# Kernel tuning notes

Hardware: AMD Instinct MI355X
Metric: run time of the kernel (lower is better)

## Reference

```python
"""One inference step (1 layer) of a hybrid streaming encoder with parallel head groups.

Layer (pre-norm, plain residual):
  h = RMSNorm(x)
  [gB | gC | xA | xL | gL] = h @ w_in          (one combined input projection, D_IN columns)
  mixer A (short gated conv, 512 ch):  outA = gB * conv3_causal(gC * xA)
  mixer B (RG-LRU, 512 ch, 8 heads):   outB = RG_LRU(conv4_causal(xL) + b) * gelu(gL)
  x = x + concat([outA, outB]) @ w_out          (one output projection)
  x = x + relu(RMSNorm(x) @ w_up)^2 @ w_down   (squared-ReLU MLP, 4*D_MODEL hidden)
final RMSNorm.

Inputs:
  x_prompt        (BATCH, SEQ, D_MODEL)       first frames of new streams (positions 0..SEQ-1)
  x_sample        (DEC_BATCH, DEC_SEQ, D_MODEL) next frames of running streams
  state_conv_a    (DEPTH, DEC_BATCH, 2, D_CONV)  last 2 conv inputs (gC*xA) of mixer A
  state_lru_conv  (DEPTH, DEC_BATCH, 3, D_LRU)   last 3 conv inputs (xL) of mixer B
  state_lru_h     (DEPTH, DEC_BATCH, D_LRU)      RG-LRU hidden state
  weights (leading DEPTH axis except the final norm gain).
Outputs (tuple):
  y_prompt            (BATCH, SEQ, D_MODEL)
  y_sample            (DEC_BATCH, DEC_SEQ, D_MODEL)
  new_conv_a_prompt   (DEPTH, BATCH, 2, D_CONV)
  new_lru_conv_prompt (DEPTH, BATCH, 3, D_LRU)
  new_lru_h_prompt    (DEPTH, BATCH, D_LRU)
  new_conv_a_sample   (DEPTH, DEC_BATCH, 2, D_CONV)
  new_lru_conv_sample (DEPTH, DEC_BATCH, 3, D_LRU)
  new_lru_h_sample    (DEPTH, DEC_BATCH, D_LRU)
"""
import jax, jax.numpy as jnp
from jax import lax

D_MODEL = 1024
BATCH = 4
SEQ = 4096
DEPTH = 1
DEC_BATCH = 32
DEC_SEQ = 64

D_CONV = 512
D_LRU = 512
D_MIX = D_CONV + D_LRU
N_LRU_HEADS = 8
LRU_HEAD_DIM = D_LRU // N_LRU_HEADS
CONV_A_WIDTH = 3
LRU_CONV_WIDTH = 4
LRU_C = 8.0
D_FF = 4 * D_MODEL
D_IN = 3 * D_CONV + 2 * D_LRU
EPS = 1e-6


def rms_norm(x, g):
    xf = x.astype(jnp.float32)
    y = xf * lax.rsqrt(jnp.mean(xf * xf, axis=-1, keepdims=True) + EPS)
    return (y * g.astype(jnp.float32)).astype(x.dtype)


def causal_depthwise_conv(x, buf, w):
    """x: (B,T,C), buf: (B,width-1,C) previous inputs, w: (width,C). Returns (y, new_buf)."""
    width = w.shape[0]
    t_len = x.shape[1]
    xp = jnp.concatenate([buf.astype(x.dtype), x], axis=1)
    y = xp[:, 0:t_len] * w[0]
    for k in range(1, width):
        y = y + xp[:, k:k + t_len] * w[k]
    return y, xp[:, t_len:]


def rg_lru(x, h0, wa, ba, wx, bx, a_param, reset_first):
    """Real-gated linear recurrent unit. x: (B,T,D_LRU), h0: (B,D_LRU)."""
    b_sz, t_len, _ = x.shape
    xh = x.reshape(b_sz, t_len, N_LRU_HEADS, LRU_HEAD_DIM)
    r = jax.nn.sigmoid(jnp.einsum("bthi,hij->bthj", xh, wa) + ba).reshape(b_sz, t_len, D_LRU)
    i = jax.nn.sigmoid(jnp.einsum("bthi,hij->bthj", xh, wx) + bx).reshape(b_sz, t_len, D_LRU)
    log_a = -LRU_C * r.astype(jnp.float32) * jax.nn.softplus(a_param.astype(jnp.float32))
    a = jnp.exp(log_a)
    mult = jnp.sqrt(-jnp.expm1(2.0 * log_a))
    if reset_first:
        mult = mult.at[:, 0].set(1.0)
    b = mult * (i * x).astype(jnp.float32)

    def step(h, ab):
        a_t, b_t = ab
        h = a_t * h + b_t
        return h, h

    h_last, hs = lax.scan(step, h0.astype(jnp.float32),
                          (jnp.swapaxes(a, 0, 1), jnp.swapaxes(b, 0, 1)))
    return jnp.swapaxes(hs, 0, 1).astype(x.dtype), h_last


def hybrid_layer(x, conv_a_buf, lru_buf, h0, reset_first, norm1_g, w_in, conv_a_w,
                 lru_conv_w, lru_conv_b, lru_wa, lru_ba, lru_wx, lru_bx, lru_a_param,
                 w_out, norm2_g, w_up, w_down):
    hn = rms_norm(x, norm1_g)
    proj = hn @ w_in
    g_b, g_c, x_a, x_l, g_l = jnp.split(
        proj, [D_CONV, 2 * D_CONV, 3 * D_CONV, 3 * D_CONV + D_LRU], axis=-1)
    c_a, new_conv_a = causal_depthwise_conv(g_c * x_a, conv_a_buf, conv_a_w)
    out_a = g_b * c_a
    c_l, new_lru_buf = causal_depthwise_conv(x_l, lru_buf, lru_conv_w)
    h_seq, h_last = rg_lru(c_l + lru_conv_b, h0, lru_wa, lru_ba, lru_wx, lru_bx,
                           lru_a_param, reset_first)
    out_b = h_seq * jax.nn.gelu(g_l)
    x = x + jnp.concatenate([out_a, out_b], axis=-1) @ w_out
    hm = rms_norm(x, norm2_g)
    x = x + jnp.square(jax.nn.relu(hm @ w_up)) @ w_down
    return x, new_conv_a, new_lru_buf, h_last


def setup_inputs(seed: int = 0) -> dict:
    key = jax.random.key(seed)
    ks = jax.random.split(key, 24)
    f32 = jnp.float32
    nrm = lambda k, s, scale: (jax.random.normal(k, s, f32) * scale)
    r0 = jax.random.uniform(ks[13], (DEPTH, D_LRU), f32, 0.9, 0.999)
    return {
        "x_prompt": nrm(ks[0], (BATCH, SEQ, D_MODEL), 1.0),
        "x_sample": nrm(ks[1], (DEC_BATCH, DEC_SEQ, D_MODEL), 1.0),
        "state_conv_a": nrm(ks[2], (DEPTH, DEC_BATCH, CONV_A_WIDTH - 1, D_CONV), 1.0),
        "state_lru_conv": nrm(ks[3], (DEPTH, DEC_BATCH, LRU_CONV_WIDTH - 1, D_LRU), 1.0),
        "state_lru_h": nrm(ks[4], (DEPTH, DEC_BATCH, D_LRU), 0.5),
        "norm1_g": 1.0 + nrm(ks[5], (DEPTH, D_MODEL), 0.02),
        "w_in": nrm(ks[6], (DEPTH, D_MODEL, D_IN), D_MODEL ** -0.5),
        "conv_a_w": nrm(ks[7], (DEPTH, CONV_A_WIDTH, D_CONV), CONV_A_WIDTH ** -0.5),
        "lru_conv_w": nrm(ks[8], (DEPTH, LRU_CONV_WIDTH, D_LRU), LRU_CONV_WIDTH ** -0.5),
        "lru_conv_b": nrm(ks[9], (DEPTH, D_LRU), 0.01),
        "lru_wa": nrm(ks[10], (DEPTH, N_LRU_HEADS, LRU_HEAD_DIM, LRU_HEAD_DIM), LRU_HEAD_DIM ** -0.5),
        "lru_ba": nrm(ks[11], (DEPTH, N_LRU_HEADS, LRU_HEAD_DIM), 0.01),
        "lru_wx": nrm(ks[12], (DEPTH, N_LRU_HEADS, LRU_HEAD_DIM, LRU_HEAD_DIM), LRU_HEAD_DIM ** -0.5),
        "lru_bx": nrm(ks[14], (DEPTH, N_LRU_HEADS, LRU_HEAD_DIM), 0.01),
        "lru_a_param": jnp.log(jnp.expm1(-jnp.log(r0))),
        "w_out": nrm(ks[15], (DEPTH, D_MIX, D_MODEL), D_MIX ** -0.5),
        "norm2_g": 1.0 + nrm(ks[16], (DEPTH, D_MODEL), 0.02),
        "w_up": nrm(ks[17], (DEPTH, D_MODEL, D_FF), D_MODEL ** -0.5),
        "w_down": nrm(ks[18], (DEPTH, D_FF, D_MODEL), D_FF ** -0.5),
        "norm_f_g": 1.0 + nrm(ks[19], (D_MODEL,), 0.02),
    }


def reference(x_prompt, x_sample, state_conv_a, state_lru_conv, state_lru_h,
              norm1_g, w_in, conv_a_w, lru_conv_w, lru_conv_b, lru_wa, lru_ba,
              lru_wx, lru_bx, lru_a_param, w_out, norm2_g, w_up, w_down, norm_f_g):
    n_p = x_prompt.shape[0]
    xp = x_prompt
    xs = x_sample
    pa, pl, ph, sa, sl, sh = [], [], [], [], [], []
    for l in range(DEPTH):
        layer_w = (norm1_g[l], w_in[l], conv_a_w[l], lru_conv_w[l], lru_conv_b[l],
                   lru_wa[l], lru_ba[l], lru_wx[l], lru_bx[l], lru_a_param[l],
                   w_out[l], norm2_g[l], w_up[l], w_down[l])
        zero_a = jnp.zeros((n_p, CONV_A_WIDTH - 1, D_CONV), xp.dtype)
        zero_l = jnp.zeros((n_p, LRU_CONV_WIDTH - 1, D_LRU), xp.dtype)
        zero_h = jnp.zeros((n_p, D_LRU), jnp.float32)
        xp, ca, cl, hl = hybrid_layer(xp, zero_a, zero_l, zero_h, True, *layer_w)
        pa.append(ca); pl.append(cl); ph.append(hl)
        xs, ca, cl, hl = hybrid_layer(xs, state_conv_a[l], state_lru_conv[l],
                                      state_lru_h[l], False, *layer_w)
        sa.append(ca); sl.append(cl); sh.append(hl)
    y_prompt = rms_norm(xp, norm_f_g)
    y_sample = rms_norm(xs, norm_f_g)
    return (y_prompt, y_sample, jnp.stack(pa), jnp.stack(pl), jnp.stack(ph),
            jnp.stack(sa), jnp.stack(sl), jnp.stack(sh))
```

## Files before the change

kernel.hip:

```cpp
#include <hip/hip_runtime.h>
#include <hip/hip_cooperative_groups.h>
#include <cstdio>
#include <cstdint>
namespace cg = cooperative_groups;
#ifndef MK_MODE
#define MK_MODE 2
#endif
namespace pg8 {
#define PG8_LAS __attribute__((address_space(3)))
typedef unsigned short bf16_t;
typedef short bf16x8 __attribute__((ext_vector_type(8)));
typedef float f32x4 __attribute__((ext_vector_type(4)));
typedef unsigned u32x4 __attribute__((ext_vector_type(4)));
constexpr int BM = 256, BK = 64, HALF = 128, HTB = HALF * BK * 2  , STAGE_BYTES = 8 * HTB, NXCD = 8, WGM = 8;

__host__ __device__ __forceinline__ int lds_byte(int r, int c) { const int st = (r >> 4) * 2 + (c >> 5), rr = r & 15, cc = c & 31, ob = rr * 64 + cc * 2; return st * 1024 + (ob ^ (((ob >> 9) & 1) << 5)); }
__host__ __device__ __forceinline__ void stage_rc(int b, int& R, int& C) { const int st = b / 1024, sb = b % 1024, swz = sb ^ (((sb >> 9) & 1) << 5); R = (st >> 1) * 16 + swz / 64; C = (st & 1) * 32 + (swz % 64) / 2; }
__host__ __device__ __forceinline__ int perm32(int rho) { const int n = rho >> 4, i = rho & 15; return 8 * (i >> 2) + 4 * n + (i & 3); }

struct Unit { int pm, pn; };
struct Gemm { const bf16_t* A; const bf16_t* Bt; int M, N, K; };

struct StaticOrder {
    int nM, nN, nwg, G, c;
// ... 304 lines not shown
__device__ __forceinline__ void xcd_barrier(const XcdBarrier& b) {
    asm volatile("s_waitcnt vmcnt(0)" ::: "memory");
    __syncthreads();
    if (threadIdx.x == 0) {
        unsigned* bar = b.bar;
        __builtin_amdgcn_s_waitcnt(0);
        unsigned nloc = b.st[0], nx = b.st[1];
        if (nloc == 0u) { xcd_barrier_complete(bar, b.x, nloc, nx); b.st[0] = nloc; b.st[1] = nx; }
        const unsigned old = xb_add(&bar[XB_XSUB(b.x)], 1u);
        const unsigned gen = old / nloc;
        if (old + 1u == (gen + 1u) * nloc) {
            __builtin_amdgcn_fence(__ATOMIC_RELEASE, "agent");
            asm volatile("s_waitcnt vmcnt(0)" ::: "memory");
            const unsigned og = xb_add(&bar[XB_TOP], 1u);
            const unsigned tg = og / nx;
            if (og + 1u == (tg + 1u) * nx) xb_add(&bar[XB_TOPGEN], 1u);
            else XB_SPIN(xb_ld(&bar[XB_TOPGEN]) == tg, bar);
            __builtin_amdgcn_fence(__ATOMIC_ACQUIRE, "agent");
            xb_add(&bar[XB_XGEN(b.x)], 1u);
            asm volatile("s_waitcnt vmcnt(0)" ::: "memory");
        } else {
            XB_SPIN(xb_ld(&bar[XB_XGEN(b.x)]) == gen, bar);
            __builtin_amdgcn_fence(__ATOMIC_ACQUIRE, "agent");
            asm volatile("s_waitcnt vmcnt(0)" ::: "memory");
        }
    }
    __syncthreads();
}
#endif
struct Args {
    const float* xp; const float* xs; const float* st_ca; const float* st_lc; const float* st_lh; const float* g1; const float* w_in; const float* conv_a_w; const float* lru_conv_w;
    const float* lru_conv_b; const float* lru_wa; const float* lru_ba; const float* lru_wx; const float* lru_bx; const float* lru_a_param; const float* w_out; const float* g2;
    const float* w_up; const float* w_down; const float* gf; float* out; unsigned char* ws; int ph_lo, ph_hi;
};
__device__ __forceinline__ float wave_sum(float v) {
#pragma unroll
    for (int o = 1; o < 64; o <<= 1) v += __shfl_xor(v, o);
    return v;
}
__device__ __forceinline__ void p0_transpose_item(const float* W, const float* g, int K, int N, bf16* WT, LAS float* scr, int item, int lane) {
    const int nblk = N / 32, kb = item / nblk, nb = item % nblk, k0 = 64 * kb, n0 = 32 * nb;
#pragma unroll 8
    for (int i = 0; i < 32; ++i) { const int kk = 2 * i + (lane >> 5); float v = W[(size_t)(k0 + kk) * N + n0 + (lane & 31)]; if (g) v *= g[k0 + kk]; scr[kk * 33 + (lane & 31)] = v; }
    LDS_WAIT(); asm volatile("" ::: "memory");
    const int c = lane & 7;
#pragma unroll
    for (int j = 0; j < 4; ++j) { const int n = (lane >> 3) + 8 * j; const LAS float* s = scr + (8 * c) * 33 + n;
        v4u o; o.x = pk2(s[0 * 33], s[1 * 33]); o.y = pk2(s[2 * 33], s[3 * 33]); o.z = pk2(s[4 * 33], s[5 * 33]); o.w = pk2(s[6 * 33], s[7 * 33]);
        *(GAS v4u*)(WT + (size_t)(n0 + n) * K + k0 + 8 * c) = o; }
    LDS_WAIT(); asm volatile("" ::: "memory");
}
__device__ __forceinline__ void rms_row_bf16(const float* xrow, const float* g, bf16* orow, int lane) {
    const GAS f32x4* xr = (const GAS f32x4*)xrow + lane; const GAS f32x4* gr = (const GAS f32x4*)g + lane;
    f32x4 v[4]; float s = 0.f;
#pragma unroll
    for (int j = 0; j < 4; ++j) { v[j] = xr[64 * j]; s += (v[j].x * v[j].x + v[j].y * v[j].y) + (v[j].z * v[j].z + v[j].w * v[j].w); }
    const float rs = 1.0f / sqrtf(wave_sum(s) * (1.f / D) + EPS);
    GAS v2u* o8 = (GAS v2u*)orow + lane;
#pragma unroll
    for (int j = 0; j < 4; ++j) { const f32x4 gg = gr[64 * j]; v2u w; w.x = pk2(v[j].x * rs * gg.x, v[j].y * rs * gg.y); w.y = pk2(v[j].z * rs * gg.z, v[j].w * rs * gg.w); o8[64 * j] = w; }
}
__device__ __forceinline__ void rms_row_f32_inplace(float* xrow, const float* g, int lane) {
    GAS f32x4* xr = (GAS f32x4*)xrow + lane; const GAS f32x4* gr = (const GAS f32x4*)g + lane;
    f32x4 v[4]; float s = 0.f;
#pragma unroll
    for (int j = 0; j < 4; ++j) { v[j] = xr[64 * j]; s += (v[j].x * v[j].x + v[j].y * v[j].y) + (v[j].z * v[j].z + v[j].w * v[j].w); }
    const float rs = 1.0f / sqrtf(wave_sum(s) * (1.f / D) + EPS);
#pragma unroll
    for (int j = 0; j < 4; ++j) { const f32x4 gg = gr[64 * j]; xr[64 * j] = v[j] * rs * gg; }
}
__device__ __forceinline__ void p0_prologue(const Args& A, LAS unsigned char* lds, int gw, int NGW, int wave, int lane) {
    LAS float* scr = (LAS float*)(lds + RING_OFF + wave * 16384);
    unsigned char* ws = A.ws;
    constexpr int I_IN = (D / 64) * (DIN / 32), I_OUT = (D / 64) * (D / 32), I_UP = (D / 64) * (FF / 32), I_DN = (FF / 64) * (D / 32);
    constexpr int NITEMS = I_IN + I_OUT + I_UP + I_DN;
    for (int it = gw; it < NITEMS; it += NGW) {
        int r = it;
        if (r < I_IN) { p0_transpose_item(A.w_in, nullptr, D, DIN, (bf16*)(ws + WS_WIN), scr, r, lane); continue; } r -= I_IN;
        if (r < I_OUT) { p0_transpose_item(A.w_out, nullptr, D, D, (bf16*)(ws + WS_WOUT), scr, r, lane); continue; } r -= I_OUT;
        if (r < I_UP) { p0_transpose_item(A.w_up, A.g2, D, FF, (bf16*)(ws + WS_WUP), scr, r, lane); continue; } r -= I_UP;
        p0_transpose_item(A.w_down, nullptr, FF, D, (bf16*)(ws + WS_WDN), scr, r, lane);
    }
    for (int idx = gw; idx < 128; idx += NGW) {
        const int hd = idx >> 4, gate = (idx >> 3) & 1, jt = (idx >> 1) & 3, ks = idx & 1, jj = lane & 15, q = lane >> 4;
        const float* W = (gate ? A.lru_wx : A.lru_wa) + hd * 4096 + 16 * jt + jj;
        float v[8];
#pragma unroll
        for (int e = 0; e < 8; ++e) v[e] = W[(32 * ks + 16 * (e >> 2) + 4 * q + (e & 3)) * 64];
        v4u o; o.x = pk2(v[0], v[1]); o.y = pk2(v[2], v[3]); o.z = pk2(v[4], v[5]); o.w = pk2(v[6], v[7]);
        *(GAS v4u*)((bf16*)(ws + WS_GW) + (size_t)idx * 512 + lane * 8) = o;
    }
    if (gw >= NGW - 8) {
        const int hd = NGW - 1 - gw, c = hd * 64 + lane; float* hc = (float*)(ws + WS_HC) + hd * 704 + lane;
#pragma unroll
        for (int k = 0; k < 4; ++k) hc[k * 64] = A.lru_conv_w[k * 512 + c];
        hc[256] = A.lru_conv_b[c]; hc[320] = A.lru_ba[c]; hc[384] = A.lru_bx[c];
        { const float x = A.lru_a_param[c]; hc[448] = x > 20.f ? x : log1pf(expf(x)); }
#pragma unroll
        for (int k = 0; k < 3; ++k) hc[512 + k * 64] = A.conv_a_w[k * 512 + c];
    }
    for (int m = gw; m < M; m += NGW) rms_row_bf16(m < MP ? A.xp + (size_t)m * D : A.xs + (size_t)(m - MP) * D, A.g1, (bf16*)(ws + WS_XN) + (size_t)m * D, lane);
}
typedef __amdgpu_buffer_rsrc_t rsrc_t;
__device__ __forceinline__ f32x4 bld_bf16x4(rsrc_t r, int voff, int soff) { const v2u w = __builtin_amdgcn_raw_buffer_load_b64(r, voff, soff, 0); f32x4 o; o.x = __uint_as_float(w.x << 16); o.y = __uint_as_float(w.x & 0xffff0000u); o.z = __uint_as_float(w.y << 16); o.w = __uint_as_float(w.y & 0xffff0000u); return o; }
__device__ __forceinline__ void bst_bf16x4(rsrc_t r, int voff, int soff, f32x4 v) { v2u w; w.x = pg8::cvt_pk_bf16(v.x, v.y); w.y = pg8::cvt_pk_bf16(v.z, v.w); __builtin_amdgcn_raw_buffer_store_b64(w, r, voff, soff, 0); }
#define MEMFENCE() asm volatile("" ::: "memory")
template <bool FINAL>
__device__ __forceinline__ void mix_item(const Args& A, rsrc_t rP, rsrc_t rM, rsrc_t rC, rsrc_t rS, int ck, int hd, int lane) {
    const int tl = lane & 15, q = lane >> 4;
    const int vg = hd * 16384 + lane * 16, vc = 131072 + hd * 2816 + q * 16, vs = hd * 256 + q * 16;
#define LDC(arr, n) __builtin_bit_cast(f32x4, __builtin_amdgcn_raw_buffer_load_b128(rC, vc, (arr) * 256 + (n) * 64, 0))
#define LDG(gate, jt, ks) __builtin_bit_cast(bf16x8, __builtin_amdgcn_raw_buffer_load_b128(rC, vg, (((gate) * 4 + (jt)) * 2 + (ks)) * 1024, 0))
    const bool is_sample = ck >= NPCHUNK, first = is_sample || ((ck & 63) == 0), lastc = is_sample || ((ck & 63) == 63);
    const int sb = is_sample ? ck - NPCHUNK : ck >> 6;
    const int row0 = ck * 64, cb = hd * 64 + 4 * q;
    const int vb0 = ((row0 + tl) * DIN + cb) * 2, mb0 = ((row0 + tl) * D + cb) * 2;
    f32x4 cl[4][4];
#pragma unroll
    for (int n = 0; n < 4; ++n) {
        const int c = cb + 16 * n;
        const f32x4 w0 = LDC(0, n), w1 = LDC(1, n), w2 = LDC(2, n), w3 = LDC(3, n), bb = LDC(4, n);
#pragma unroll
        for (int m = 0; m < 4; ++m) {
            f32x4 x[4];
#pragma unroll
            for (int k = 0; k < 4; ++k) {
                if (m > 0 || k == 3) x[k] = bld_bf16x4(rP, vb0, ((16 * m - 3 + k) * DIN + 1536 + 16 * n) * 2);
                else { const int tk = tl - 3 + k;
                    if (!first || tk >= 0) x[k] = bld_bf16x4(rP, vb0 - (3 - k) * DIN * 2, (1536 + 16 * n) * 2);
                    else if (is_sample) x[k] = *(const f32x4*)(A.st_lc + (size_t)(sb * 3 + 3 + tk) * 512 + c);
                    else x[k] = (f32x4){0.f, 0.f, 0.f, 0.f}; } }
            cl[m][n] = bb + w0 * x[0] + w1 * x[1] + w2 * x[2] + w3 * x[3];
            if (FINAL && m == 3) { if (lastc && tl >= 13) *(f32x4*)(A.out + (is_sample ? O_LCS : O_LCP) + (size_t)(sb * 3 + tl - 13) * 512 + c) = x[3]; }
        }
        if (n & 1) asm volatile("" : "+v"(cl[0][n - 1]), "+v"(cl[1][n - 1]), "+v"(cl[2][n - 1]), "+v"(cl[3][n - 1]), "+v"(cl[0][n]), "+v"(cl[1][n]), "+v"(cl[2][n]), "+v"(cl[3][n]) :: "memory");
    }
    bf16x8 bfr[4][2];
#pragma unroll
    for (int m = 0; m < 4; ++m)
#pragma unroll
        for (int ks = 0; ks < 2; ++ks) { v4u w; const f32x4 a = cl[m][2 * ks], b = cl[m][2 * ks + 1];
            w.x = pg8::cvt_pk_bf16(a.x, a.y); w.y = pg8::cvt_pk_bf16(a.z, a.w); w.z = pg8::cvt_pk_bf16(b.x, b.y); w.w = pg8::cvt_pk_bf16(b.z, b.w); bfr[m][ks] = __builtin_bit_cast(bf16x8, w); }
    const bool reset0 = !is_sample && ((ck & 63) == 0) && tl == 0;
#pragma unroll
    for (int jt = 0; jt < 4; ++jt) {
        const int c = cb + 16 * jt;
        const bf16x8 ar0 = LDG(0, jt, 0), ar1 = LDG(0, jt, 1), ai0 = LDG(1, jt, 0), ai1 = LDG(1, jt, 1);
        const f32x4 ba4 = LDC(5, jt), bx4 = LDC(6, jt), sp4 = LDC(7, jt);
        f32x4 hc = {0.f, 0.f, 0.f, 0.f}, ac = {1.f, 1.f, 1.f, 1.f};
        if (FINAL) {
            if (is_sample) hc = *(const f32x4*)(A.st_lh + (size_t)sb * 512 + c);
            else for (int i = ck & ~63; i < ck; ++i) { const f32x4 pv = __builtin_bit_cast(f32x4, __builtin_amdgcn_raw_buffer_load_b128(rS, vs, i * 4096 + jt * 64, 0)), sv = __builtin_bit_cast(f32x4, __builtin_amdgcn_raw_buffer_load_b128(rS, vs, i * 4096 + 2048 + jt * 64, 0)); hc = pv * hc + sv; }
        }
#pragma unroll
        for (int m = 0; m < 4; ++m) {
            f32x4 zr = {0.f, 0.f, 0.f, 0.f}, zi = {0.f, 0.f, 0.f, 0.f};
            zr = __builtin_amdgcn_mfma_f32_16x16x32_bf16(ar0, bfr[m][0], zr, 0, 0, 0); zr = __builtin_amdgcn_mfma_f32_16x16x32_bf16(ar1, bfr[m][1], zr, 0, 0, 0);
            zi = __builtin_amdgcn_mfma_f32_16x16x32_bf16(ai0, bfr[m][0], zi, 0, 0, 0); zi = __builtin_amdgcn_mfma_f32_16x16x32_bf16(ai1, bfr[m][1], zi, 0, 0, 0);
            f32x4 hv;
#pragma unroll
            for (int r = 0; r < 4; ++r) {
                const float rr = sigmoidf_(zr[r] + ba4[r]), ii = sigmoidf_(zi[r] + bx4[r]);
                const float la = -8.0f * rr * sp4[r], x2 = 2.0f * la;
                float a = fast_exp(la);
                float t = 1.0f - a * a; if (x2 > -0.02f) t = -x2 * (1.0f + x2 * (0.5f + x2 * (1.0f / 6.0f)));
                float mult = __builtin_amdgcn_sqrtf(t); if (m == 0 && reset0) mult = 1.0f;
                float b = mult * (ii * cl[m][jt][r]);
                { const float ap = dpp_shr<1>(a, 1.0f), bp = dpp_shr<1>(b, 0.0f); b = fmaf(a, bp, b); a = a * ap; }
                { const float ap = dpp_shr<2>(a, 1.0f), bp = dpp_shr<2>(b, 0.0f); b = fmaf(a, bp, b); a = a * ap; }
                { const float ap = dpp_shr<4>(a, 1.0f), bp = dpp_shr<4>(b, 0.0f); b = fmaf(a, bp, b); a = a * ap; }
                { const float ap = dpp_shr<8>(a, 1.0f), bp = dpp_shr<8>(b, 0.0f); b = fmaf(a, bp, b); a = a * ap; }
                const float h = fmaf(a, hc[r], b); hv[r] = h;
                hc[r] = __shfl(h, lane | 15);
                if (!FINAL) ac[r] = ac[r] * __shfl(a, lane | 15);
            }
            if (FINAL) {
                const f32x4 g = bld_bf16x4(rP, vb0, (16 * m * DIN + 2048 + 16 * jt) * 2); f32x4 o;
#pragma unroll
                for (int r = 0; r < 4; ++r) { const float gg = g[r]; o[r] = hv[r] * gg * sigmoidf_(1.5957691216f * (gg + 0.044715f * gg * gg * gg)); }
                bst_bf16x4(rM, mb0, (16 * m * D + 512 + 16 * jt) * 2, o);
            }
        }
        if (FINAL) { if (lastc && tl == 15) *(f32x4*)(A.out + (is_sample ? O_LHS : O_LHP) + (size_t)sb * 512 + c) = hc; }
        else if (tl == 0) { __builtin_amdgcn_raw_buffer_store_b128(__builtin_bit_cast(v4u, ac), rS, vs, ck * 4096 + jt * 64, 0); __builtin_amdgcn_raw_buffer_store_b128(__builtin_bit_cast(v4u, hc), rS, vs, ck * 4096 + 2048 + jt * 64, 0); }
        MEMFENCE();
    }
    if (FINAL) {
#pragma unroll
        for (int n = 0; n < 4; ++n) {
            const int c = cb + 16 * n;
            const f32x4 w0 = LDC(8, n), w1 = LDC(9, n), w2 = LDC(10, n);
#pragma unroll
            for (int m = 0; m < 4; ++m) {
                f32x4 u[3];
#pragma unroll
                for (int k = 0; k < 3; ++k) {
                    if (m > 0 || k == 2) { const int so = ((16 * m - 2 + k) * DIN + 16 * n) * 2; u[k] = bld_bf16x4(rP, vb0, so + 1024) * bld_bf16x4(rP, vb0, so + 2048); }
                    else { const int tk = tl - 2 + k;
                        if (!first || tk >= 0) { const int vo = vb0 - (2 - k) * DIN * 2; u[k] = bld_bf16x4(rP, vo, 16 * n * 2 + 1024) * bld_bf16x4(rP, vo, 16 * n * 2 + 2048); }
                        else if (is_sample) u[k] = *(const f32x4*)(A.st_ca + (size_t)(sb * 2 + 2 + tk) * 512 + c);
                        else u[k] = (f32x4){0.f, 0.f, 0.f, 0.f}; } }
                const f32x4 ca = w0 * u[0] + w1 * u[1] + w2 * u[2], gb = bld_bf16x4(rP, vb0, (16 * m * DIN + 16 * n) * 2);
                bst_bf16x4(rM, mb0, (16 * m * D + 16 * n) * 2, gb * ca);
                if (m == 3) { if (lastc && tl >= 14) *(f32x4*)(A.out + (is_sample ? O_CAS : O_CAP) + (size_t)(sb * 2 + tl - 14) * 512 + c) = u[2]; }
            }
            MEMFENCE();
        }
    }
#undef LDC
#undef LDG
}
constexpr int N_PHASES = 8;
__global__ void __launch_bounds__(NWAVES * 64, 2) fwd_kernel(Args args) {
    extern __shared__ __attribute__((aligned(16))) unsigned char lds_raw[];
    LAS unsigned char* lds = (LAS unsigned char*)lds_raw;
    const int tid = threadIdx.x, lane = tid & 63, wave = __builtin_amdgcn_readfirstlane(tid >> 6);
    const int G = gridDim.x, bx = blockIdx.x, vcu = (G % 8 == 0) ? (bx % 8) * (G / 8) + bx / 8 : bx;
    const int gw = vcu * NWAVES + wave, NGW = G * NWAVES;
    unsigned char* ws = args.ws;
#if MK_MODE == 2
    volatile LAS unsigned* MISC = (volatile LAS unsigned*)(lds + MISC_OFF);
    for (int u = tid; u < (LDS_BYTES - LDSCTL_OFF) / 4; u += NWAVES * 64) ((LAS unsigned*)(lds + LDSCTL_OFF))[u] = 0u;
    __syncthreads();
    XcdBarrier bar = xcd_barrier_post((unsigned*)(ws + WS_CTL) + CW_BAR, MISC + 8);
#define GRID_BAR() xcd_barrier(bar)
#elif MK_MODE == 0
    cg::grid_group grid = cg::this_grid();
#define GRID_BAR() grid.sync()
#else
#define GRID_BAR() do {} while (0)
#endif
    const int lo = args.ph_lo, hi = args.ph_hi;
#ifndef PH_MASK
#define PH_MASK 0xff
#endif
#define IN(k) (((PH_MASK >> (k)) & 1) && lo <= (k) && (k) < hi)
#define SEAM(k) do { if (IN(k) && IN((k) + 1)) GRID_BAR(); } while (0)

    if (IN(0)) { p0_prologue(args, lds, gw, NGW, wave, lane); } SEAM(0);
    if (IN(1)) {
        pg8::Gemm g{(const bf16*)(ws + WS_XN), (const bf16*)(ws + WS_WIN), M, DIN, D}; pg8::StaticOrder S; S.init(M, DIN, G, bx);
        pg8::EpiProj E{(bf16*)(ws + WS_PROJ), DIN};
        pg8::gemm_phase<pg8::EpiProj, pg8::StaticOrder, PG8_ALIGN, PG8_SP2>(lds + RING_OFF, g, S, E);
    } SEAM(1);
    const rsrc_t rP = __builtin_amdgcn_make_buffer_rsrc((void*)(ws + WS_PROJ), 0, (int)((size_t)M * DIN * 2), 0x00020000), rM = __builtin_amdgcn_make_buffer_rsrc((void*)(ws + WS_MIX), 0, (int)((size_t)M * D * 2), 0x00020000),
        rC = __builtin_amdgcn_make_buffer_rsrc((void*)(ws + WS_GW), 0, 131072 + 8 * 2816, 0x00020000), rS = __builtin_amdgcn_make_buffer_rsrc((void*)(ws + WS_SUM), 0, NPCHUNK * 4096, 0x00020000);
    if (IN(2)) { for (int it = gw; it < NPCHUNK * 8; it += NGW) mix_item<false>(args, rP, rM, rC, rS, it >> 3, it & 7, lane); } SEAM(2);
    if (IN(3)) { for (int it = gw; it < NCHUNK * 8; it += NGW) mix_item<true>(args, rP, rM, rC, rS, it >> 3, it & 7, lane); } SEAM(3);
    if (IN(4)) {
        pg8::Gemm g{(const bf16*)(ws + WS_MIX), (const bf16*)(ws + WS_WOUT), M, D, D}; pg8::StaticOrder S; S.init(M, D, G, bx);
        pg8::EpiX1 E{args.xp, args.xs, args.out, (bf16*)(ws + WS_XN), (float*)(ws + WS_SS)};
        pg8::gemm_phase<pg8::EpiX1, pg8::StaticOrder, PG8_ALIGN, PG8_SP2>(lds + RING_OFF, g, S, E);
    } SEAM(4);
    if (IN(5)) {
        pg8::Gemm g{(const bf16*)(ws + WS_XN), (const bf16*)(ws + WS_WUP), M, FF, D}; pg8::StaticOrder S; S.init(M, FF, G, bx);
        pg8::EpiUp E{(bf16*)(ws + WS_H), (const float*)(ws + WS_SS), EPS};
        pg8::gemm_phase<pg8::EpiUp, pg8::StaticOrder, PG8_ALIGN, PG8_SP2>(lds + RING_OFF, g, S, E);
    } SEAM(5);
    if (IN(6)) {
        pg8::Gemm g{(const bf16*)(ws + WS_H), (const bf16*)(ws + WS_WDN), M, D, FF}; pg8::StaticOrder S; S.init(M, D, G, bx);
        pg8::EpiDown E{args.out};
        pg8::gemm_phase<pg8::EpiDown, pg8::StaticOrder, PG8_ALIGN, PG8_SP2>(lds + RING_OFF, g, S, E);
    } SEAM(6);
    if (IN(7)) { for (int m = gw; m < M; m += NGW) rms_row_f32_inplace(args.out + (size_t)m * D, args.gf, lane); }
#undef IN
#undef SEAM
}

extern "C" void kernel_launch(void* const* d_in, const int* in_sizes, int n_in, void* d_out, int out_size, void* d_ws, size_t ws_size, hipStream_t stream) {
    static int grid = 0;
    if (grid == 0) {
        if (n_in != 20 || out_size != (int)O_END || ws_size < WS_END) { fprintf(stderr, "kernel_launch: unexpected shapes (n_in %d out %d ws %zu)\n", n_in, out_size, ws_size); grid = -1; return; }
        int dev = 0, cus = 0, per_cu = 0;
        if (hipGetDevice(&dev) != hipSuccess || hipDeviceGetAttribute(&cus, hipDeviceAttributeMultiprocessorCount, dev) != hipSuccess) { grid = -1; return; }
        if (hipFuncSetAttribute((const void*)fwd_kernel, hipFuncAttributeMaxDynamicSharedMemorySize, LDS_BYTES) != hipSuccess) { fprintf(stderr, "kernel_launch: hipFuncSetAttribute failed\n"); grid = -1; return; }
        if (hipOccupancyMaxActiveBlocksPerMultiprocessor(&per_cu, (const void*)fwd_kernel, NWAVES * 64, LDS_BYTES) != hipSuccess || per_cu < 1) { fprintf(stderr, "kernel_launch: occupancy query says %d blocks per CU\n", per_cu); per_cu = 1; }
        (void)hipGetLastError();
        grid = cus;
    }
    if (grid < 0) return;
    Args a{};
    a.xp = (const float*)d_in[0]; a.xs = (const float*)d_in[1]; a.st_ca = (const float*)d_in[2]; a.st_lc = (const float*)d_in[3]; a.st_lh = (const float*)d_in[4]; a.g1 = (const float*)d_in[5];
    a.w_in = (const float*)d_in[6]; a.conv_a_w = (const float*)d_in[7]; a.lru_conv_w = (const float*)d_in[8]; a.lru_conv_b = (const float*)d_in[9]; a.lru_wa = (const float*)d_in[10];
    a.lru_ba = (const float*)d_in[11]; a.lru_wx = (const float*)d_in[12]; a.lru_bx = (const float*)d_in[13]; a.lru_a_param = (const float*)d_in[14]; a.w_out = (const float*)d_in[15];
    a.g2 = (const float*)d_in[16]; a.w_up = (const float*)d_in[17]; a.w_down = (const float*)d_in[18]; a.gf = (const float*)d_in[19]; a.out = (float*)d_out; a.ws = (unsigned char*)d_ws;
#if MK_MODE == 1
    for (int p = 0; p < N_PHASES; ++p) { a.ph_lo = p; a.ph_hi = p + 1; hipLaunchKernelGGL(fwd_kernel, dim3(grid), dim3(NWAVES * 64), LDS_BYTES, stream, a); }
#elif MK_MODE == 0
    a.ph_lo = 0; a.ph_hi = N_PHASES;
    void* kargs[] = {&a};
    hipError_t e = hipLaunchCooperativeKernel((const void*)fwd_kernel, dim3(grid), dim3(NWAVES * 64), kargs, LDS_BYTES, stream);
    if (e != hipSuccess) fprintf(stderr, "kernel_launch: cooperative launch failed: %s (grid %d)\n", hipGetErrorString(e), grid);
#else
    if (hipMemsetAsync((char*)d_ws + WS_CTL, 0, CTL_ZERO_BYTES, stream) != hipSuccess) { fprintf(stderr, "kernel_launch: memset failed\n"); return; }
    a.ph_lo = 0; a.ph_hi = N_PHASES;
    hipLaunchKernelGGL(fwd_kernel, dim3(grid), dim3(NWAVES * 64), LDS_BYTES, stream, a);
#endif
    const hipError_t le = hipPeekAtLastError();
    if (le != hipSuccess) fprintf(stderr, "kernel_launch: launch failed: %s\n", hipGetErrorName(le));
}
```

Before: 822.6 us.

## Widen mixer loads to 8-channel bf16 vectors and parallelize chunk-prefix carry scan

The RG-LRU gate weights are re-permuted so that each lane owns 8 contiguous channels. The mixer phase can then issue 128-bit bf16 loads and stores instead of 64-bit ones, and output stores are batched. The serial loop over prior chunk summaries is replaced by a per-lane 4-element fold followed by a DPP Kogge-Stone scan across the 16 lanes. The mixer template is also merged into a runtime flag, and an optional PH_REP macro (off by default) repeats phases for profiling. This trades more live registers for fewer memory instructions and shorter serial dependency chains.

```diff
diff --git a/kernel.hip b/kernel.hip
--- a/kernel.hip
+++ b/kernel.hip
@@ -410,11 +410,11 @@
         p0_transpose_item(A.w_down, nullptr, FF, D, (bf16*)(ws + WS_WDN), scr, r, lane);
     }
     for (int idx = gw; idx < 128; idx += NGW) {
-        const int hd = idx >> 4, gate = (idx >> 3) & 1, jt = (idx >> 1) & 3, ks = idx & 1, jj = lane & 15, q = lane >> 4;
-        const float* W = (gate ? A.lru_wx : A.lru_wa) + hd * 4096 + 16 * jt + jj;
+        const int hd = idx >> 4, gate = (idx >> 3) & 1, jt = (idx >> 1) & 3, ks = idx & 1, jj = lane & 15, qa = lane >> 4;
+        const float* W = (gate ? A.lru_wx : A.lru_wa) + hd * 4096 + 32 * (jt >> 1) + 8 * (jj >> 2) + 4 * (jt & 1) + (jj & 3);
         float v[8];
 #pragma unroll
-        for (int e = 0; e < 8; ++e) v[e] = W[(32 * ks + 16 * (e >> 2) + 4 * q + (e & 3)) * 64];
+        for (int e = 0; e < 8; ++e) v[e] = W[(32 * ks + 8 * qa + e) * 64];
         v4u o; o.x = pk2(v[0], v[1]); o.y = pk2(v[2], v[3]); o.z = pk2(v[4], v[5]); o.w = pk2(v[6], v[7]);
         *(GAS v4u*)((bf16*)(ws + WS_GW) + (size_t)idx * 512 + lane * 8) = o;
     }
@@ -430,108 +430,134 @@
     for (int m = gw; m < M; m += NGW) rms_row_bf16(m < MP ? A.xp + (size_t)m * D : A.xs + (size_t)(m - MP) * D, A.g1, (bf16*)(ws + WS_XN) + (size_t)m * D, lane);
 }
 typedef __amdgpu_buffer_rsrc_t rsrc_t;
-__device__ __forceinline__ f32x4 bld_bf16x4(rsrc_t r, int voff, int soff) { const v2u w = __builtin_amdgcn_raw_buffer_load_b64(r, voff, soff, 0); f32x4 o; o.x = __uint_as_float(w.x << 16); o.y = __uint_as_float(w.x & 0xffff0000u); o.z = __uint_as_float(w.y << 16); o.w = __uint_as_float(w.y & 0xffff0000u); return o; }
-__device__ __forceinline__ void bst_bf16x4(rsrc_t r, int voff, int soff, f32x4 v) { v2u w; w.x = pg8::cvt_pk_bf16(v.x, v.y); w.y = pg8::cvt_pk_bf16(v.z, v.w); __builtin_amdgcn_raw_buffer_store_b64(w, r, voff, soff, 0); }
+struct f32x8 { f32x4 lo, hi; };
+__device__ __forceinline__ f32x8 bld_bf16x8(rsrc_t r, int voff, int soff) { const v4u w = __builtin_amdgcn_raw_buffer_load_b128(r, voff, soff, 0); f32x8 o;
+    o.lo.x = __uint_as_float(w.x << 16); o.lo.y = __uint_as_float(w.x & 0xffff0000u); o.lo.z = __uint_as_float(w.y << 16); o.lo.w = __uint_as_float(w.y & 0xffff0000u);
+    o.hi.x = __uint_as_float(w.z << 16); o.hi.y = __uint_as_float(w.z & 0xffff0000u); o.hi.z = __uint_as_float(w.w << 16); o.hi.w = __uint_as_float(w.w & 0xffff0000u); return o; }
+__device__ __forceinline__ v4u pack_bf16x8(f32x4 lo, f32x4 hi) { v4u w; w.x = pg8::cvt_pk_bf16(lo.x, lo.y); w.y = pg8::cvt_pk_bf16(lo.z, lo.w); w.z = pg8::cvt_pk_bf16(hi.x, hi.y); w.w = pg8::cvt_pk_bf16(hi.z, hi.w); return w; }
+__device__ __forceinline__ f32x4 bld_f32x4(rsrc_t r, int voff, int soff) { return __builtin_bit_cast(f32x4, __builtin_amdgcn_raw_buffer_load_b128(r, voff, soff, 0)); }
 #define MEMFENCE() asm volatile("" ::: "memory")
-template <bool FINAL>
-__device__ __forceinline__ void mix_item(const Args& A, rsrc_t rP, rsrc_t rM, rsrc_t rC, rsrc_t rS, int ck, int hd, int lane) {
+#define KS_STEP(S, a, b) { const float ap_ = dpp_shr<S>(a, 1.0f), bp_ = dpp_shr<S>(b, 0.0f); b = fmaf(a, bp_, b); a = a * ap_; }
+__device__ __forceinline__ void mix_item(const Args& A, rsrc_t rP, rsrc_t rM, rsrc_t rC, rsrc_t rS, int ck, int hd, int lane, bool fin) {
     const int tl = lane & 15, q = lane >> 4;
-    const int vg = hd * 16384 + lane * 16, vc = 131072 + hd * 2816 + q * 16, vs = hd * 256 + q * 16;
-#define LDC(arr, n) __builtin_bit_cast(f32x4, __builtin_amdgcn_raw_buffer_load_b128(rC, vc, (arr) * 256 + (n) * 64, 0))
+    const int vg = hd * 16384 + lane * 16, vc = 131072 + hd * 2816 + q * 32;
+#define LDC(arr, off) bld_f32x4(rC, vc, (arr) * 256 + (off))
 #define LDG(gate, jt, ks) __builtin_bit_cast(bf16x8, __builtin_amdgcn_raw_buffer_load_b128(rC, vg, (((gate) * 4 + (jt)) * 2 + (ks)) * 1024, 0))
     const bool is_sample = ck >= NPCHUNK, first = is_sample || ((ck & 63) == 0), lastc = is_sample || ((ck & 63) == 63);
     const int sb = is_sample ? ck - NPCHUNK : ck >> 6;
-    const int row0 = ck * 64, cb = hd * 64 + 4 * q;
+    const int row0 = ck * 64, cb = hd * 64 + 8 * q;
     const int vb0 = ((row0 + tl) * DIN + cb) * 2, mb0 = ((row0 + tl) * D + cb) * 2;
-    f32x4 cl[4][4];
-#pragma unroll
-    for (int n = 0; n < 4; ++n) {
-        const int c = cb + 16 * n;
-        const f32x4 w0 = LDC(0, n), w1 = LDC(1, n), w2 = LDC(2, n), w3 = LDC(3, n), bb = LDC(4, n);
+    const int vs = cb * 4 + ((ck & ~63) + 4 * tl) * 4096;
+    f32x8 cl[4][2];
+#pragma unroll
+    for (int ks = 0; ks < 2; ++ks) {
+        const int c = cb + 32 * ks;
+        f32x4 wl[4], wh[4];
+#pragma unroll
+        for (int k = 0; k < 4; ++k) { wl[k] = LDC(k, ks * 128); wh[k] = LDC(k, ks * 128 + 16); }
+        const f32x4 bl = LDC(4, ks * 128), bh = LDC(4, ks * 128 + 16);
 #pragma unroll
         for (int m = 0; m < 4; ++m) {
-            f32x4 x[4];
+            f32x8 x[4];
 #pragma unroll
             for (int k = 0; k < 4; ++k) {
-                if (m > 0 || k == 3) x[k] = bld_bf16x4(rP, vb0, ((16 * m - 3 + k) * DIN + 1536 + 16 * n) * 2);
+                if (m > 0 || k == 3) x[k] = bld_bf16x8(rP, vb0, ((16 * m - 3 + k) * DIN + 1536 + 32 * ks) * 2);
                 else { const int tk = tl - 3 + k;
-                    if (!first || tk >= 0) x[k] = bld_bf16x4(rP, vb0 - (3 - k) * DIN * 2, (1536 + 16 * n) * 2);
-                    else if (is_sample) x[k] = *(const f32x4*)(A.st_lc + (size_t)(sb * 3 + 3 + tk) * 512 + c);
-                    else x[k] = (f32x4){0.f, 0.f, 0.f, 0.f}; } }
-            cl[m][n] = bb + w0 * x[0] + w1 * x[1] + w2 * x[2] + w3 * x[3];
-            if (FINAL && m == 3) { if (lastc && tl >= 13) *(f32x4*)(A.out + (is_sample ? O_LCS : O_LCP) + (size_t)(sb * 3 + tl - 13) * 512 + c) = x[3]; }
+                    if (!first || tk >= 0) x[k] = bld_bf16x8(rP, vb0 - (3 - k) * DIN * 2, (1536 + 32 * ks) * 2);
+                    else if (is_sample) { const float* p = A.st_lc + (size_t)(sb * 3 + 3 + tk) * 512 + c; x[k].lo = *(const f32x4*)p; x[k].hi = *(const f32x4*)(p + 4); }
+                    else { x[k].lo = (f32x4){0.f, 0.f, 0.f, 0.f}; x[k].hi = x[k].lo; } } }
+            cl[m][ks].lo = bl + wl[0] * x[0].lo + wl[1] * x[1].lo + wl[2] * x[2].lo + wl[3] * x[3].lo;
+            cl[m][ks].hi = bh + wh[0] * x[0].hi + wh[1] * x[1].hi + wh[2] * x[2].hi + wh[3] * x[3].hi;
+            if (m == 3) { if (fin && lastc && tl >= 13) { float* p = A.out + (is_sample ? O_LCS : O_LCP) + (size_t)(sb * 3 + tl - 13) * 512 + c; *(f32x4*)p = x[3].lo; *(f32x4*)(p + 4) = x[3].hi; } }
         }
-        if (n & 1) asm volatile("" : "+v"(cl[0][n - 1]), "+v"(cl[1][n - 1]), "+v"(cl[2][n - 1]), "+v"(cl[3][n - 1]), "+v"(cl[0][n]), "+v"(cl[1][n]), "+v"(cl[2][n]), "+v"(cl[3][n]) :: "memory");
+        asm volatile("" : "+v"(cl[0][ks].lo), "+v"(cl[0][ks].hi), "+v"(cl[1][ks].lo), "+v"(cl[1][ks].hi), "+v"(cl[2][ks].lo), "+v"(cl[2][ks].hi), "+v"(cl[3][ks].lo), "+v"(cl[3][ks].hi) :: "memory");
     }
     bf16x8 bfr[4][2];
 #pragma unroll
     for (int m = 0; m < 4; ++m)
 #pragma unroll
-        for (int ks = 0; ks < 2; ++ks) { v4u w; const f32x4 a = cl[m][2 * ks], b = cl[m][2 * ks + 1];
-            w.x = pg8::cvt_pk_bf16(a.x, a.y); w.y = pg8::cvt_pk_bf16(a.z, a.w); w.z = pg8::cvt_pk_bf16(b.x, b.y); w.w = pg8::cvt_pk_bf16(b.z, b.w); bfr[m][ks] = __builtin_bit_cast(bf16x8, w); }
+        for (int ks = 0; ks < 2; ++ks) bfr[m][ks] = __builtin_bit_cast(bf16x8, pack_bf16x8(cl[m][ks].lo, cl[m][ks].hi));
     const bool reset0 = !is_sample && ((ck & 63) == 0) && tl == 0;
 #pragma unroll
-    for (int jt = 0; jt < 4; ++jt) {
-        const int c = cb + 16 * jt;
-        const bf16x8 ar0 = LDG(0, jt, 0), ar1 = LDG(0, jt, 1), ai0 = LDG(1, jt, 0), ai1 = LDG(1, jt, 1);
-        const f32x4 ba4 = LDC(5, jt), bx4 = LDC(6, jt), sp4 = LDC(7, jt);
-        f32x4 hc = {0.f, 0.f, 0.f, 0.f}, ac = {1.f, 1.f, 1.f, 1.f};
-        if (FINAL) {
-            if (is_sample) hc = *(const f32x4*)(A.st_lh + (size_t)sb * 512 + c);
-            else for (int i = ck & ~63; i < ck; ++i) { const f32x4 pv = __builtin_bit_cast(f32x4, __builtin_amdgcn_raw_buffer_load_b128(rS, vs, i * 4096 + jt * 64, 0)), sv = __builtin_bit_cast(f32x4, __builtin_amdgcn_raw_buffer_load_b128(rS, vs, i * 4096 + 2048 + jt * 64, 0)); hc = pv * hc + sv; }
+    for (int ks = 0; ks < 2; ++ks) {
+        f32x4 hv[4][2];
+#pragma unroll
+        for (int jj = 0; jj < 2; ++jj) {
+            const int jt = 2 * ks + jj, c = cb + 32 * ks + 4 * jj;
+            const bf16x8 ar0 = LDG(0, jt, 0), ar1 = LDG(0, jt, 1), ai0 = LDG(1, jt, 0), ai1 = LDG(1, jt, 1);
+            const f32x4 ba4 = LDC(5, ks * 128 + jj * 16), bx4 = LDC(6, ks * 128 + jj * 16), sp4 = LDC(7, ks * 128 + jj * 16);
+            f32x4 hc = {0.f, 0.f, 0.f, 0.f}, ac = {1.f, 1.f, 1.f, 1.f};
+            if (fin) {
+                if (is_sample) hc = *(const f32x4*)(A.st_lh + (size_t)sb * 512 + c);
+                else {
+                    f32x4 pa = {1.f, 1.f, 1.f, 1.f}, sa = {0.f, 0.f, 0.f, 0.f};
+#pragma unroll
+                    for (int u = 0; u < 4; ++u) { f32x4 pv = bld_f32x4(rS, vs, u * 4096 + (32 * ks + 4 * jj) * 4), sv = bld_f32x4(rS, vs, u * 4096 + 2048 + (32 * ks + 4 * jj) * 4);
+                        if ((ck & ~63) + 4 * tl + u >= ck) { pv = (f32x4){1.f, 1.f, 1.f, 1.f}; sv = (f32x4){0.f, 0.f, 0.f, 0.f}; }
+                        sa = pv * sa + sv; pa = pv * pa; }
+#pragma unroll
+                    for (int r = 0; r < 4; ++r) { float a = pa[r], b = sa[r]; KS_STEP(1, a, b) KS_STEP(2, a, b) KS_STEP(4, a, b) KS_STEP(8, a, b) hc[r] = __shfl(b, lane | 15); }
+                }
+            }
+#pragma unroll
+            for (int m = 0; m < 4; ++m) {
+                f32x4 zr = {0.f, 0.f, 0.f, 0.f}, zi = {0.f, 0.f, 0.f, 0.f};
+                zr = __builtin_amdgcn_mfma_f32_16x16x32_bf16(ar0, bfr[m][0], zr, 0, 0, 0); zr = __builtin_amdgcn_mfma_f32_16x16x32_bf16(ar1, bfr[m][1], zr, 0, 0, 0);
+                zi = __builtin_amdgcn_mfma_f32_16x16x32_bf16(ai0, bfr[m][0], zi, 0, 0, 0); zi = __builtin_amdgcn_mfma_f32_16x16x32_bf16(ai1, bfr[m][1], zi, 0, 0, 0);
+                const f32x4 clv = jj ? cl[m][ks].hi : cl[m][ks].lo;
+#pragma unroll
+                for (int r = 0; r < 4; ++r) {
+                    const float rr = sigmoidf_(zr[r] + ba4[r]), ii = sigmoidf_(zi[r] + bx4[r]);
+                    const float la = -8.0f * rr * sp4[r], x2 = 2.0f * la;
+                    float a = fast_exp(la);
+                    float t = 1.0f - a * a; if (x2 > -0.02f) t = -x2 * (1.0f + x2 * (0.5f + x2 * (1.0f / 6.0f)));
+                    float mult = __builtin_amdgcn_sqrtf(t); if (m == 0 && reset0) mult = 1.0f;
+                    float b = mult * (ii * clv[r]);
+                    KS_STEP(1, a, b) KS_STEP(2, a, b) KS_STEP(4, a, b) KS_STEP(8, a, b)
+                    const float h = fmaf(a, hc[r], b); hv[m][jj][r] = h;
+                    hc[r] = __shfl(h, lane | 15);
+                    if (!fin) ac[r] = ac[r] * __shfl(a, lane | 15);
+                }
+            }
+            if (fin) { if (lastc && tl == 15) *(f32x4*)(A.out + (is_sample ? O_LHS : O_LHP) + (size_t)sb * 512 + c) = hc; }
+            else if (tl == 0) { __builtin_amdgcn_raw_buffer_store_b128(__builtin_bit_cast(v4u, ac), rS, cb * 4, ck * 4096 + (32 * ks + 4 * jj) * 4, 0); __builtin_amdgcn_raw_buffer_store_b128(__builtin_bit_cast(v4u, hc), rS, cb * 4, ck * 4096 + 2048 + (32 * ks + 4 * jj) * 4, 0); }
         }
-#pragma unroll
-        for (int m = 0; m < 4; ++m) {
-            f32x4 zr = {0.f, 0.f, 0.f, 0.f}, zi = {0.f, 0.f, 0.f, 0.f};
-            zr = __builtin_amdgcn_mfma_f32_16x16x32_bf16(ar0, bfr[m][0], zr, 0, 0, 0); zr = __builtin_amdgcn_mfma_f32_16x16x32_bf16(ar1, bfr[m][1], zr, 0, 0, 0);
-            zi = __builtin_amdgcn_mfma_f32_16x16x32_bf16(ai0, bfr[m][0], zi, 0, 0, 0); zi = __builtin_amdgcn_mfma_f32_16x16x32_bf16(ai1, bfr[m][1], zi, 0, 0, 0);
-            f32x4 hv;
-#pragma unroll
-            for (int r = 0; r < 4; ++r) {
-                const float rr = sigmoidf_(zr[r] + ba4[r]), ii = sigmoidf_(zi[r] + bx4[r]);
-                const float la = -8.0f * rr * sp4[r], x2 = 2.0f * la;
-                float a = fast_exp(la);
-                float t = 1.0f - a * a; if (x2 > -0.02f) t = -x2 * (1.0f + x2 * (0.5f + x2 * (1.0f / 6.0f)));
-                float mult = __builtin_amdgcn_sqrtf(t); if (m == 0 && reset0) mult = 1.0f;
-                float b = mult * (ii * cl[m][jt][r]);
-                { const float ap = dpp_shr<1>(a, 1.0f), bp = dpp_shr<1>(b, 0.0f); b = fmaf(a, bp, b); a = a * ap; }
-                { const float ap = dpp_shr<2>(a, 1.0f), bp = dpp_shr<2>(b, 0.0f); b = fmaf(a, bp, b); a = a * ap; }
-                { const float ap = dpp_shr<4>(a, 1.0f), bp = dpp_shr<4>(b, 0.0f); b = fmaf(a, bp, b); a = a * ap; }
-                { const float ap = dpp_shr<8>(a, 1.0f), bp = dpp_shr<8>(b, 0.0f); b = fmaf(a, bp, b); a = a * ap; }
-                const float h = fmaf(a, hc[r], b); hv[r] = h;
-                hc[r] = __shfl(h, lane | 15);
-                if (!FINAL) ac[r] = ac[r] * __shfl(a, lane | 15);
-            }
-            if (FINAL) {
-                const f32x4 g = bld_bf16x4(rP, vb0, (16 * m * DIN + 2048 + 16 * jt) * 2); f32x4 o;
-#pragma unroll
-                for (int r = 0; r < 4; ++r) { const float gg = g[r]; o[r] = hv[r] * gg * sigmoidf_(1.5957691216f * (gg + 0.044715f * gg * gg * gg)); }
-                bst_bf16x4(rM, mb0, (16 * m * D + 512 + 16 * jt) * 2, o);
+        if (fin) {
+#pragma unroll
+            for (int m = 0; m < 4; ++m) {
+                const f32x8 g = bld_bf16x8(rP, vb0, (16 * m * DIN + 2048 + 32 * ks) * 2); f32x4 ol, oh;
+#pragma unroll
+                for (int r = 0; r < 4; ++r) { const float g0 = g.lo[r], g1 = g.hi[r];
+                    ol[r] = hv[m][0][r] * g0 * sigmoidf_(1.5957691216f * (g0 + 0.044715f * g0 * g0 * g0)); oh[r] = hv[m][1][r] * g1 * sigmoidf_(1.5957691216f * (g1 + 0.044715f * g1 * g1 * g1)); }
+                __builtin_amdgcn_raw_buffer_store_b128(pack_bf16x8(ol, oh), rM, mb0, (16 * m * D + 512 + 32 * ks) * 2, 0);
             }
         }
-        if (FINAL) { if (lastc && tl == 15) *(f32x4*)(A.out + (is_sample ? O_LHS : O_LHP) + (size_t)sb * 512 + c) = hc; }
-        else if (tl == 0) { __builtin_amdgcn_raw_buffer_store_b128(__builtin_bit_cast(v4u, ac), rS, vs, ck * 4096 + jt * 64, 0); __builtin_amdgcn_raw_buffer_store_b128(__builtin_bit_cast(v4u, hc), rS, vs, ck * 4096 + 2048 + jt * 64, 0); }
         MEMFENCE();
     }
-    if (FINAL) {
-#pragma unroll
-        for (int n = 0; n < 4; ++n) {
-            const int c = cb + 16 * n;
-            const f32x4 w0 = LDC(8, n), w1 = LDC(9, n), w2 = LDC(10, n);
+    if (fin) {
+#pragma unroll
+        for (int ks = 0; ks < 2; ++ks) {
+            const int c = cb + 32 * ks;
+            f32x4 wl[3], wh[3];
+#pragma unroll
+            for (int k = 0; k < 3; ++k) { wl[k] = LDC(8 + k, ks * 128); wh[k] = LDC(8 + k, ks * 128 + 16); }
+            v4u ow[4];
 #pragma unroll
             for (int m = 0; m < 4; ++m) {
-                f32x4 u[3];
+                f32x8 u[3];
 #pragma unroll
                 for (int k = 0; k < 3; ++k) {
-                    if (m > 0 || k == 2) { const int so = ((16 * m - 2 + k) * DIN + 16 * n) * 2; u[k] = bld_bf16x4(rP, vb0, so + 1024) * bld_bf16x4(rP, vb0, so + 2048); }
+                    if (m > 0 || k == 2) { const int so = ((16 * m - 2 + k) * DIN + 32 * ks) * 2; const f32x8 gc = bld_bf16x8(rP, vb0, so + 1024), xa = bld_bf16x8(rP, vb0, so + 2048); u[k].lo = gc.lo * xa.lo; u[k].hi = gc.hi * xa.hi; }
                     else { const int tk = tl - 2 + k;
-                        if (!first || tk >= 0) { const int vo = vb0 - (2 - k) * DIN * 2; u[k] = bld_bf16x4(rP, vo, 16 * n * 2 + 1024) * bld_bf16x4(rP, vo, 16 * n * 2 + 2048); }
-                        else if (is_sample) u[k] = *(const f32x4*)(A.st_ca + (size_t)(sb * 2 + 2 + tk) * 512 + c);
-                        else u[k] = (f32x4){0.f, 0.f, 0.f, 0.f}; } }
-                const f32x4 ca = w0 * u[0] + w1 * u[1] + w2 * u[2], gb = bld_bf16x4(rP, vb0, (16 * m * DIN + 16 * n) * 2);
-                bst_bf16x4(rM, mb0, (16 * m * D + 16 * n) * 2, gb * ca);
-                if (m == 3) { if (lastc && tl >= 14) *(f32x4*)(A.out + (is_sample ? O_CAS : O_CAP) + (size_t)(sb * 2 + tl - 14) * 512 + c) = u[2]; }
+                        if (!first || tk >= 0) { const int vo = vb0 - (2 - k) * DIN * 2; const f32x8 gc = bld_bf16x8(rP, vo, 32 * ks * 2 + 1024), xa = bld_bf16x8(rP, vo, 32 * ks * 2 + 2048); u[k].lo = gc.lo * xa.lo; u[k].hi = gc.hi * xa.hi; }
+                        else if (is_sample) { const float* p = A.st_ca + (size_t)(sb * 2 + 2 + tk) * 512 + c; u[k].lo = *(const f32x4*)p; u[k].hi = *(const f32x4*)(p + 4); }
+                        else { u[k].lo = (f32x4){0.f, 0.f, 0.f, 0.f}; u[k].hi = u[k].lo; } } }
+                const f32x8 gb = bld_bf16x8(rP, vb0, (16 * m * DIN + 32 * ks) * 2);
+                ow[m] = pack_bf16x8(gb.lo * (wl[0] * u[0].lo + wl[1] * u[1].lo + wl[2] * u[2].lo), gb.hi * (wh[0] * u[0].hi + wh[1] * u[1].hi + wh[2] * u[2].hi));
+                if (m == 3) { if (lastc && tl >= 14) { float* p = A.out + (is_sample ? O_CAS : O_CAP) + (size_t)(sb * 2 + tl - 14) * 512 + c; *(f32x4*)p = u[2].lo; *(f32x4*)(p + 4) = u[2].hi; } }
             }
+#pragma unroll
+            for (int m = 0; m < 4; ++m) __builtin_amdgcn_raw_buffer_store_b128(ow[m], rM, mb0, (16 * m * D + 32 * ks) * 2, 0);
             MEMFENCE();
         }
     }
@@ -565,31 +591,47 @@
 #define IN(k) (((PH_MASK >> (k)) & 1) && lo <= (k) && (k) < hi)
 #define SEAM(k) do { if (IN(k) && IN((k) + 1)) GRID_BAR(); } while (0)
 
-    if (IN(0)) { p0_prologue(args, lds, gw, NGW, wave, lane); } SEAM(0);
-    if (IN(1)) {
+#ifndef PH_REP
+#define PH_REP 0
+#endif
+#define REPS(k) (1 + ((PH_REP >> (k)) & 1))
+    if (IN(0)) for (int rep = 0; rep < REPS(0); ++rep) { if (rep) GRID_BAR(); p0_prologue(args, lds, gw, NGW, wave, lane); }
+    SEAM(0);
+    if (IN(1)) for (int rep = 0; rep < REPS(1); ++rep) {
+        if (rep) GRID_BAR();
         pg8::Gemm g{(const bf16*)(ws + WS_XN), (const bf16*)(ws + WS_WIN), M, DIN, D}; pg8::StaticOrder S; S.init(M, DIN, G, bx);
         pg8::EpiProj E{(bf16*)(ws + WS_PROJ), DIN};
         pg8::gemm_phase<pg8::EpiProj, pg8::StaticOrder, PG8_ALIGN, PG8_SP2>(lds + RING_OFF, g, S, E);
-    } SEAM(1);
+    }
+    SEAM(1);
     const rsrc_t rP = __builtin_amdgcn_make_buffer_rsrc((void*)(ws + WS_PROJ), 0, (int)((size_t)M * DIN * 2), 0x00020000), rM = __builtin_amdgcn_make_buffer_rsrc((void*)(ws + WS_MIX), 0, (int)((size_t)M * D * 2), 0x00020000),
         rC = __builtin_amdgcn_make_buffer_rsrc((void*)(ws + WS_GW), 0, 131072 + 8 * 2816, 0x00020000), rS = __builtin_amdgcn_make_buffer_rsrc((void*)(ws + WS_SUM), 0, NPCHUNK * 4096, 0x00020000);
-    if (IN(2)) { for (int it = gw; it < NPCHUNK * 8; it += NGW) mix_item<false>(args, rP, rM, rC, rS, it >> 3, it & 7, lane); } SEAM(2);
-    if (IN(3)) { for (int it = gw; it < NCHUNK * 8; it += NGW) mix_item<true>(args, rP, rM, rC, rS, it >> 3, it & 7, lane); } SEAM(3);
-    if (IN(4)) {
+    for (int pass = 0; pass < 2; ++pass) {
+        if (IN(2 + pass)) for (int rep = 0; rep < REPS(2 + pass); ++rep) { if (rep) GRID_BAR();
+            const int nit = pass ? NCHUNK * 8 : NPCHUNK * 8;
+            for (int it = gw; it < nit; it += NGW) mix_item(args, rP, rM, rC, rS, it >> 3, it & 7, lane, pass != 0); }
+        SEAM(2 + pass);
+    }
+    if (IN(4)) for (int rep = 0; rep < REPS(4); ++rep) {
+        if (rep) GRID_BAR();
         pg8::Gemm g{(const bf16*)(ws + WS_MIX), (const bf16*)(ws + WS_WOUT), M, D, D}; pg8::StaticOrder S; S.init(M, D, G, bx);
         pg8::EpiX1 E{args.xp, args.xs, args.out, (bf16*)(ws + WS_XN), (float*)(ws + WS_SS)};
         pg8::gemm_phase<pg8::EpiX1, pg8::StaticOrder, PG8_ALIGN, PG8_SP2>(lds + RING_OFF, g, S, E);
-    } SEAM(4);
-    if (IN(5)) {
+    }
+    SEAM(4);
+    if (IN(5)) for (int rep = 0; rep < REPS(5); ++rep) {
+        if (rep) GRID_BAR();
         pg8::Gemm g{(const bf16*)(ws + WS_XN), (const bf16*)(ws + WS_WUP), M, FF, D}; pg8::StaticOrder S; S.init(M, FF, G, bx);
         pg8::EpiUp E{(bf16*)(ws + WS_H), (const float*)(ws + WS_SS), EPS};
         pg8::gemm_phase<pg8::EpiUp, pg8::StaticOrder, PG8_ALIGN, PG8_SP2>(lds + RING_OFF, g, S, E);
-    } SEAM(5);
+    }
+    SEAM(5);
     if (IN(6)) {
         pg8::Gemm g{(const bf16*)(ws + WS_H), (const bf16*)(ws + WS_WDN), M, D, FF}; pg8::StaticOrder S; S.init(M, D, G, bx);
         pg8::EpiDown E{args.out};
         pg8::gemm_phase<pg8::EpiDown, pg8::StaticOrder, PG8_ALIGN, PG8_SP2>(lds + RING_OFF, g, S, E);
-    } SEAM(6);
+    }
+    SEAM(6);
     if (IN(7)) { for (int m = gw; m < M; m += NGW) rms_row_f32_inplace(args.out + (size_t)m * D, args.gf, lane); }
 #undef IN
 #undef SEAM
```

Result: faster. 779.4 us (-5.2%).
